# Optimization experiments

Hardware: AMD Instinct MI355X
Metric: run time of the kernel (lower is better)

## Reference

```python
import math
import jax, jax.numpy as jnp
from jax import lax

D_MODEL = 1024
BATCH = 4
SEQ = 4096
DEPTH = 2
DEC_BATCH = 32
DEC_SEQ = 2048

GRID_W = 64
N_BRANCH = 3
BRANCH_WIDTH = D_MODEL // 2
ROPE_THETA = 10000.0
EPS = 1e-6
NEG = -1e30
A_QK_DIM = 64
A_V_DIM = 2 * A_QK_DIM
A_HEADS = BRANCH_WIDTH // A_V_DIM
A_QK_WIDTH = 2 * A_HEADS * A_QK_DIM
Q_BLOCK = 128
B_HEAD_DIM = 64
B_HEADS = BRANCH_WIDTH // B_HEAD_DIM
NA_KH = 8
NA_KW = 16
C_GROUPS = ((128, 1), (512, 4), (2048, 16))
C_HEAD_DIM = 128
C_HEADS_PER_GROUP = BRANCH_WIDTH // C_HEAD_DIM
C_HEADS = len(C_GROUPS) * C_HEADS_PER_GROUP
C_QKV_WIDTH = C_HEADS * C_HEAD_DIM
C_QBLOCK = 64
COL_A_Q = 0
COL_A_K = COL_A_Q + A_QK_WIDTH
COL_A_V = COL_A_K + A_QK_WIDTH
COL_B_Q = COL_A_V + BRANCH_WIDTH
COL_B_K = COL_B_Q + BRANCH_WIDTH
COL_B_V = COL_B_K + BRANCH_WIDTH
COL_C_Q = COL_B_V + BRANCH_WIDTH
COL_C_K = COL_C_Q + C_QKV_WIDTH
COL_C_V = COL_C_K + C_QKV_WIDTH
COL_Z = COL_C_V + C_QKV_WIDTH
COL_G = COL_Z + N_BRANCH * BRANCH_WIDTH
IN_WIDTH = COL_G + N_BRANCH * D_MODEL


def rms_norm(x, g):
    xf = x.astype(jnp.float32)
    y = xf * lax.rsqrt(jnp.mean(xf * xf, axis=-1, keepdims=True) + EPS) * g.astype(jnp.float32)
    return y.astype(x.dtype)


def rope_tables(S, d):
    inv = ROPE_THETA ** (-jnp.arange(0, d, 2, dtype=jnp.float32) / d)
    ang = jnp.arange(S, dtype=jnp.float32)[:, None] * inv[None, :]
    return jnp.cos(ang), jnp.sin(ang)


def apply_rope(x, cos, sin):
    half = x.shape[-1] // 2
    xf = x.astype(jnp.float32)
    x1, x2 = xf[..., :half], xf[..., half:]
    return jnp.concatenate([x1 * cos - x2 * sin, x2 * cos + x1 * sin], axis=-1).astype(x.dtype)


def split_heads(t, n, d):
    B, S, _ = t.shape
    return t.reshape(B, S, n, d).transpose(0, 2, 1, 3)


def merge_heads(t):
    B, H, S, d = t.shape
    return t.transpose(0, 2, 1, 3).reshape(B, S, H * d)


def diff_attention(q, k, v, lam):
    B, H, _, S, dq = q.shape
    nblk = S // Q_BLOCK
    scale = dq ** -0.5
    q_blocks = q.reshape(B, H, 2, nblk, Q_BLOCK, dq).transpose(3, 0, 1, 2, 4, 5)

    def block(qb):
        s = jnp.einsum('bhmqd,bhmkd->bhmqk', qb, k).astype(jnp.float32) * scale
        p = jax.nn.softmax(s, axis=-1)
        w = p[:, :, 0] - lam * p[:, :, 1]
        return jnp.einsum('bhqk,bhkd->bhqd', w.astype(v.dtype), v)

    o = lax.map(block, q_blocks)
    return o.transpose(1, 2, 0, 3, 4).reshape(B, H, S, v.shape[-1])


def neighborhood_attention(q, k, v, rpb):
    B, H, S, d = q.shape
    rows = S // GRID_W
    kh = min(NA_KH, rows)
    scale = d ** -0.5
    q = q.reshape(B, H, rows, GRID_W, d)
    k = k.reshape(B, H, rows, GRID_W, d)
    v = v.reshape(B, H, rows, GRID_W, d)
    qc = jnp.arange(GRID_W)
    kc = jnp.arange(GRID_W)
    cs = jnp.clip(qc - NA_KW // 2, 0, GRID_W - NA_KW)
    col_ok = (kc[None, :] >= cs[:, None]) & (kc[None, :] < cs[:, None] + NA_KW)
    col_off = jnp.clip(kc[None, :] - qc[:, None], -(NA_KW - 1), NA_KW - 1) + NA_KW - 1
    rpb_cols = rpb.astype(jnp.float32)[:, :, col_off]

    def row(r):
        rs = jnp.clip(r - kh // 2, 0, rows - kh)
        qr = lax.dynamic_index_in_dim(q, r, axis=2, keepdims=False)
        kr = lax.dynamic_slice_in_dim(k, rs, kh, axis=2)
        vr = lax.dynamic_slice_in_dim(v, rs, kh, axis=2)
        row_off = rs + jnp.arange(kh) - r + NA_KH - 1
        bias = rpb_cols[:, row_off].transpose(0, 2, 1, 3)
        s = jnp.einsum('bhqd,bhrkd->bhqrk', qr, kr).astype(jnp.float32) * scale + bias[None]
        s = jnp.where(col_ok[:, None, :], s, NEG)
        p = jax.nn.softmax(s, axis=(-2, -1))
        return jnp.einsum('bhqrk,bhrkd->bhqd', p.astype(v.dtype), vr)

    o = lax.map(row, jnp.arange(rows))
    return o.transpose(1, 2, 0, 3, 4).reshape(B, H, S, d)


def dilated_group(q, k, v, window, dil):
    B, H, S, d = q.shape
    L = S // dil
    hw = window // (2 * dil)
    scale = d ** -0.5

    def sub(t):
        return t.reshape(B, H, L, dil, d).transpose(0, 1, 3, 2, 4)

    qs, ks, vs = sub(q), sub(k), sub(v)
    nb = -(-L // C_QBLOCK)
    Lp = nb * C_QBLOCK
    span = C_QBLOCK + 2 * hw
    qs = jnp.pad(qs, ((0, 0), (0, 0), (0, 0), (0, Lp - L), (0, 0)))
    kv_pad = ((0, 0), (0, 0), (0, 0), (hw, Lp - L + hw), (0, 0))
    ks = jnp.pad(ks, kv_pad)
    vs = jnp.pad(vs, kv_pad)
    qi = jnp.arange(C_QBLOCK)
    kj = jnp.arange(span)
    band = jnp.abs(kj[None, :] - hw - qi[:, None]) <= hw

    def blk(b):
        start = b * C_QBLOCK
        q_b = lax.dynamic_slice_in_dim(qs, start, C_QBLOCK, axis=3)
        k_b = lax.dynamic_slice_in_dim(ks, start, span, axis=3)
        v_b = lax.dynamic_slice_in_dim(vs, start, span, axis=3)
        key_idx = start + kj - hw
        ok = band & ((key_idx >= 0) & (key_idx < L))[None, :]
        s = jnp.einsum('bhrqd,bhrkd->bhrqk', q_b, k_b).astype(jnp.float32) * scale
        s = jnp.where(ok, s, NEG)
        m = jnp.max(s, axis=-1, keepdims=True)
        e = jnp.exp(s - m)
        den = jnp.sum(e, axis=-1, keepdims=True)
        o = jnp.einsum('bhrqk,bhrkd->bhrqd', (e / den).astype(v_b.dtype), v_b)
        return o, (m + jnp.log(den))[..., 0]

    o, lse = lax.map(blk, jnp.arange(nb))
    o = o.transpose(1, 2, 3, 0, 4, 5).reshape(B, H, dil, Lp, d)[:, :, :, :L]
    lse = lse.transpose(1, 2, 3, 0, 4).reshape(B, H, dil, Lp)[:, :, :, :L]
    o = o.transpose(0, 1, 3, 2, 4).reshape(B, H, S, d)
    lse = lse.transpose(0, 1, 3, 2).reshape(B, H, S)
    return o, lse


def dilated_mixture(q, k, v):
    outs, lses = [], []
    for g, (window, dil) in enumerate(C_GROUPS):
        sl = slice(g * C_HEADS_PER_GROUP, (g + 1) * C_HEADS_PER_GROUP)
        o, lse = dilated_group(q[:, sl], k[:, sl], v[:, sl], window, dil)
        outs.append(o)
        lses.append(lse)
    alpha = jax.nn.softmax(jnp.stack(lses, axis=0), axis=0)
    y = jnp.einsum('gbhs,gbhsd->bhsd', alpha, jnp.stack(outs, axis=0).astype(jnp.float32))
    return y.astype(q.dtype)


def encoder_layer(x, c, layer_idx, cos_a, sin_a, cos_c, sin_c, ln_g, w_ada, b_ada, w_in,
                  qn_a, kn_a, lam_q1, lam_k1, lam_q2, lam_k2, subln_a, qn_b, kn_b, rpb_b,
                  qn_c, kn_c, w_br, w_out):
    B, S, _ = x.shape
    mod = jax.nn.silu(c) @ w_ada + b_ada
    shift, scale, gate = jnp.split(mod, 3, axis=-1)
    h = rms_norm(x, ln_g) * (1.0 + scale[:, None, :]) + shift[:, None, :]

    def cols(lo, width):
        return h @ w_in[:, lo:lo + width]

    qa = cols(COL_A_Q, A_QK_WIDTH).reshape(B, S, A_HEADS, 2, A_QK_DIM).transpose(0, 2, 3, 1, 4)
    ka = cols(COL_A_K, A_QK_WIDTH).reshape(B, S, A_HEADS, 2, A_QK_DIM).transpose(0, 2, 3, 1, 4)
    va = split_heads(cols(COL_A_V, BRANCH_WIDTH), A_HEADS, A_V_DIM)
    qa = apply_rope(rms_norm(qa, qn_a), cos_a, sin_a)
    ka = apply_rope(rms_norm(ka, kn_a), cos_a, sin_a)
    lam_init = 0.8 - 0.6 * math.exp(-0.3 * layer_idx)
    f32 = jnp.float32
    lam = (jnp.exp(jnp.sum(lam_q1.astype(f32) * lam_k1.astype(f32)))
           - jnp.exp(jnp.sum(lam_q2.astype(f32) * lam_k2.astype(f32))) + lam_init)
    ya = diff_attention(qa, ka, va, lam)
    ya = merge_heads(rms_norm(ya, subln_a) * (1.0 - lam_init))

    qb = rms_norm(split_heads(cols(COL_B_Q, BRANCH_WIDTH), B_HEADS, B_HEAD_DIM), qn_b)
    kb = rms_norm(split_heads(cols(COL_B_K, BRANCH_WIDTH), B_HEADS, B_HEAD_DIM), kn_b)
    vb = split_heads(cols(COL_B_V, BRANCH_WIDTH), B_HEADS, B_HEAD_DIM)
    yb = merge_heads(neighborhood_attention(qb, kb, vb, rpb_b))

    qc = apply_rope(rms_norm(split_heads(cols(COL_C_Q, C_QKV_WIDTH), C_HEADS, C_HEAD_DIM), qn_c), cos_c, sin_c)
    kc = apply_rope(rms_norm(split_heads(cols(COL_C_K, C_QKV_WIDTH), C_HEADS, C_HEAD_DIM), kn_c), cos_c, sin_c)
    vc = split_heads(cols(COL_C_V, C_QKV_WIDTH), C_HEADS, C_HEAD_DIM)
    yc = merge_heads(dilated_mixture(qc, kc, vc))

    merged = None
    for i, y_i in enumerate((ya, yb, yc)):
        z = cols(COL_Z + i * BRANCH_WIDTH, BRANCH_WIDTH)
        g = cols(COL_G + i * D_MODEL, D_MODEL)
        u = jax.nn.sigmoid(g) * ((y_i * jax.nn.silu(z)) @ w_br[i])
        merged = u if merged is None else merged + u
    out = merged @ w_out
    return x + gate[:, None, :] * out


def setup_inputs(seed: int = 0) -> dict:
    key = jax.random.key(seed)
    ks = jax.random.split(key, 22)
    f32 = jnp.float32

    def nrm(k, shape, s):
        return jax.random.normal(k, shape, f32) * s

    def gain(k, shape):
        return 1.0 + 0.02 * jax.random.normal(k, shape, f32)

    return {
        'x_prompt': nrm(ks[0], (BATCH, SEQ, D_MODEL), 1.0),
        'x_sample': nrm(ks[1], (DEC_BATCH, DEC_SEQ, D_MODEL), 1.0),
        'c_prompt': nrm(ks[2], (BATCH, D_MODEL), 1.0),
        'c_sample': nrm(ks[3], (DEC_BATCH, D_MODEL), 1.0),
        'ln_g': gain(ks[4], (DEPTH, D_MODEL)),
        'w_ada': nrm(ks[5], (DEPTH, D_MODEL, 3 * D_MODEL), D_MODEL ** -0.5),
        'b_ada': nrm(ks[6], (DEPTH, 3 * D_MODEL), 0.02),
        'w_in': nrm(ks[7], (DEPTH, D_MODEL, IN_WIDTH), D_MODEL ** -0.5),
        'qn_a': gain(ks[8], (DEPTH, A_QK_DIM)),
        'kn_a': gain(ks[9], (DEPTH, A_QK_DIM)),
# ... rest of the reference not shown
```

## Files before the change

kernel.hip:

```cpp
#include <hip/hip_runtime.h>
#include <hip/hip_cooperative_groups.h>
#include <cstdio>
#include <cstdint>
namespace cg = cooperative_groups;
__device__ __forceinline__ int otid() { int t = threadIdx.x; asm volatile("" : "+v"(t)); return t; }
namespace pg8 {
#define PG8_LAS __attribute__((address_space(3)))
typedef unsigned short bf16_t;
typedef short bf16x8 __attribute__((ext_vector_type(8)));
typedef float f32x4 __attribute__((ext_vector_type(4)));
typedef unsigned u32x4 __attribute__((ext_vector_type(4)));
constexpr int BM = 256, BK = 64, HALF = 128, HTB = HALF * BK * 2  , STAGE_BYTES = 8 * HTB, NXCD = 8, WGM = 8;

__host__ __device__ __forceinline__ int lds_byte(int r, int c) { const int st = (r >> 4) * 2 + (c >> 5), rr = r & 15, cc = c & 31, ob = rr * 64 + cc * 2; return st * 1024 + (ob ^ (((ob >> 9) & 1) << 5)); }
__host__ __device__ __forceinline__ void stage_rc(int b, int& R, int& C) { const int st = b / 1024, sb = b % 1024, swz = sb ^ (((sb >> 9) & 1) << 5); R = (st >> 1) * 16 + swz / 64; C = (st & 1) * 32 + (swz % 64) / 2; }
__host__ __device__ __forceinline__ int perm32(int rho) { const int n = rho >> 4, i = rho & 15; return 8 * (i >> 2) + 4 * n + (i & 3); }

struct Unit { int pm, pn; };
struct Gemm { const bf16_t* A; const bf16_t* Bt; int M, N, K, lda; };

struct StaticOrder {
    int nM, nN, nwg, G, c;
    __host__ __device__ void init(int M, int N, int G_, int c_) { nM = M / BM; nN = N / BM; nwg = nM * nN; G = G_; c = c_; }
    __host__ __device__ bool next(int i, Unit& u) const {
// ... 330 lines not shown
        pa.x = pk2(a[0], a[1]); pa.y = pk2(a[2], a[3]); pb.x = pk2(b[0], b[1]); pb.y = pk2(b[2], b[3]);
    }
    __device__ __forceinline__ void operator()(const f32x4 (&acc)[2][2][4][2], const pg8::Unit& u, int wr, int wc, int fr, int fq) const {
        const int pn = u.pn, ty = tile_type(pn);
        const int rl0 = wr * 64 + fr;
        const size_t rowg0 = (size_t)u.pm * 256 + rl0;
        if (ty == 1 || ty == 2) {
            const bool isq = (ty == 1) ? (pn < 2) : (pn < 8);
            const float* g = gtab + ((ty == 1 ? 0 : 2) + (isq ? 0 : 1)) * 128 + 8 * fq;
            const float qs = isq ? 0.125f * LOG2E : 1.f;
            bf16_t* pb = P + rowg0 * NIN + pn * 256 + 64 * wc + 8 * fq;
#pragma unroll
            for (int ai = 0; ai < 2; ++ai)
#pragma unroll
                for (int m = 0; m < 4; ++m) {
                    float ss = dot4(acc[ai][0][m][0]) + dot4(acc[ai][0][m][1]) + dot4(acc[ai][1][m][0]) + dot4(acc[ai][1][m][1]);
                    ss += __shfl_xor(ss, 16); ss += __shfl_xor(ss, 32);
                    const float rs = rsqrtf(ss * (1.f / 64.f) + EPS) * qs;
                    const int roff = ai * 128 + m * 16;
                    const int gq = row0 + (int)rowg0 + roff; const int pos = gq & (seq_len_of(gq) - 1);
                    const float* cp = cosA + pos * 32 + 8 * fq; const float* sp = sinA + pos * 32 + 8 * fq;
                    u32x2 pa0, pb0, pa1, pb1;
                    piece(acc[ai][0][m][0], acc[ai][1][m][0], rs, g, g + 32, cp, sp, ty == 1, pa0, pb0);
                    piece(acc[ai][0][m][1], acc[ai][1][m][1], rs, g + 4, g + 36, cp + 4, sp + 4, ty == 1, pa1, pb1);
                    *(u32x4*)(pb + (size_t)roff * NIN) = (u32x4){pa0.x, pa0.y, pa1.x, pa1.y};
                    *(u32x4*)(pb + (size_t)roff * NIN + 32) = (u32x4){pb0.x, pb0.y, pb1.x, pb1.y};
                    __builtin_amdgcn_sched_barrier(0);
                }
        } else if (ty == 3) {
            const bool isq = pn < 18;
            const float qs = isq ? 0.08838834764831845f * LOG2E : 1.f;
            const int hh = wc >> 1, w0 = wc & 1;
#pragma unroll
            for (int ai = 0; ai < 2; ++ai)
#pragma unroll
                for (int m = 0; m < 4; ++m) {
                    float ss = dot4(acc[ai][0][m][0]) + dot4(acc[ai][0][m][1]) + dot4(acc[ai][1][m][0]) + dot4(acc[ai][1][m][1]);
                    ss += __shfl_xor(ss, 16); ss += __shfl_xor(ss, 32);
                    if (fq == 0) xch[(ai * 128 + m * 16 + rl0) * 4 + wc] = ss;
                    __builtin_amdgcn_sched_barrier(0);
                }
            __syncthreads();
            const int dlo = 32 * w0 + 8 * fq;
            const float* g = gtab + (isq ? 4 : 5) * 128 + dlo;
            bf16_t* pb = P + rowg0 * NIN + pn * 256 + 128 * hh + dlo;
#pragma unroll
            for (int ai = 0; ai < 2; ++ai)
#pragma unroll
                for (int m = 0; m < 4; ++m) {
                    const int roff = ai * 128 + m * 16;
                    const f32x2 t2 = *(LAS const f32x2*)(xch + (roff + rl0) * 4 + 2 * hh);
                    const float rs = rsqrtf((t2[0] + t2[1]) * (1.f / 128.f) + EPS) * qs;
                    const int gq = row0 + (int)rowg0 + roff; const int pos = gq & (seq_len_of(gq) - 1);
                    const float* cp = cosC + pos * 64 + dlo; const float* sp = sinC + pos * 64 + dlo;
                    u32x2 pa0, pb0, pa1, pb1;
                    piece(acc[ai][0][m][0], acc[ai][1][m][0], rs, g, g + 64, cp, sp, true, pa0, pb0);
                    piece(acc[ai][0][m][1], acc[ai][1][m][1], rs, g + 4, g + 68, cp + 4, sp + 4, true, pa1, pb1);
                    *(u32x4*)(pb + (size_t)roff * NIN) = (u32x4){pa0.x, pa0.y, pa1.x, pa1.y};
                    *(u32x4*)(pb + (size_t)roff * NIN + 64) = (u32x4){pb0.x, pb0.y, pb1.x, pb1.y};
                    __builtin_amdgcn_sched_barrier(0);
                }
        } else {
            bf16_t* pb = P + rowg0 * NIN + pn * 256 + 32 * wc + 8 * fq;
#pragma unroll
            for (int ai = 0; ai < 2; ++ai)
#pragma unroll
                for (int m = 0; m < 4; ++m)
#pragma unroll
                    for (int bj = 0; bj < 2; ++bj) {
                        f32x4 v0 = acc[ai][bj][m][0], v1 = acc[ai][bj][m][1];
                        if (ty == 4) {
#pragma unroll
                            for (int e = 0; e < 4; ++e) { v0[e] = siluf_(v0[e]); v1[e] = siluf_(v1[e]); }
                        } else if (ty == 5) {
#pragma unroll
                            for (int e = 0; e < 4; ++e) { v0[e] = sigmoidf_(v0[e]); v1[e] = sigmoidf_(v1[e]); }
                        }
                        *(u32x4*)(pb + (size_t)(ai * 128 + m * 16) * NIN + bj * 128) = pack8(v0, v1);
                        __builtin_amdgcn_sched_barrier(0);
                    }
        }
    }
};

struct BrOrder {
    int G, c, ntile;
    __device__ __forceinline__ bool next(int i, pg8::Unit& u) const {
        const int tk = i / 3, br = i - 3 * tk, tile = c + tk * G; if (tile >= ntile) return false;
        u.pm = (tile >> 2) + br * (TCMAX / 256); u.pn = (tile & 3) + br * 4; return true;
    }
    __device__ __forceinline__ void a_ready(const pg8::Unit&) const {}
    __device__ __forceinline__ void done(const pg8::Unit&) const {}
};

struct EpiBr {
    static constexpr bool PERM = true, AFTER_DRAIN = false;
    bf16_t* P;
    __device__ __forceinline__ void operator()(const f32x4 (&acc)[2][2][4][2], const pg8::Unit& u, int wr, int wc, int fr, int fq) const {
        const int br = u.pm >> 7, pm = u.pm & 127, pn = u.pn & 3;
        const size_t row0 = (size_t)pm * 256 + wr * 64 + fr; const int col0 = pn * 256 + 32 * wc + 8 * fq;
#pragma unroll
        for (int ai = 0; ai < 2; ++ai)
#pragma unroll
            for (int m = 0; m < 4; ++m)
#pragma unroll
                for (int bj = 0; bj < 2; ++bj) {
                    const size_t row = row0 + ai * 128 + m * 16; const int col = col0 + bj * 128;
                    const u32x4 sg = *(const u32x4*)(P + row * NIN + COL_G + br * 1024 + col);
                    f32x4 v0 = acc[ai][bj][m][0], v1 = acc[ai][bj][m][1];
                    v0[0] *= bflo(sg.x); v0[1] *= bfhi(sg.x); v0[2] *= bflo(sg.y); v0[3] *= bfhi(sg.y);
                    v1[0] *= bflo(sg.z); v1[1] *= bfhi(sg.z); v1[2] *= bflo(sg.w); v1[3] *= bfhi(sg.w);
                    float* mt = (float*)(P + row * NIN + 1024) + col;
                    if (br > 0) { v0 += *(const f32x4*)mt; v1 += *(const f32x4*)(mt + 4); }
                    if (br < 2) { *(f32x4*)mt = v0; *(f32x4*)(mt + 4) = v1; }
                    else *(u32x4*)(P + row * NIN + col) = pack8(v0, v1);
                }
    }
};

struct EpiOut {
    static constexpr bool PERM = true, AFTER_DRAIN = false;
    const float* xp; const float* xs; float* out; const float* mod_l; int row0, layer;
    __device__ __forceinline__ void operator()(const f32x4 (&acc)[2][2][4][2], const pg8::Unit& u, int wr, int wc, int fr, int fq) const {
        const int g0 = row0 + u.pm * 256 + wr * 64 + fr; const int col0 = u.pn * 256 + 32 * wc + 8 * fq;
#pragma unroll
        for (int ai = 0; ai < 2; ++ai)
#pragma unroll
            for (int m = 0; m < 4; ++m) {
                const int g = g0 + ai * 128 + m * 16;
                const float* gt = mod_l + (size_t)seq_of(g) * 3072 + 2048;
                const float* xr = (layer == 0) ? ((g < NPROMPT) ? xp + (size_t)g * DM : xs + (size_t)(g - NPROMPT) * DM) : out + (size_t)g * DM;
                float* orow = out + (size_t)g * DM;
#pragma unroll
                for (int bj = 0; bj < 2; ++bj) {
                    const int col = col0 + bj * 128;
                    const f32x4 g0v = *(const f32x4*)(gt + col), g1v = *(const f32x4*)(gt + col + 4);
                    const f32x4 x0 = *(const f32x4*)(xr + col), x1 = *(const f32x4*)(xr + col + 4);
                    *(f32x4*)(orow + col) = x0 + g0v * acc[ai][bj][m][0];
                    *(f32x4*)(orow + col + 4) = x1 + g1v * acc[ai][bj][m][1];
                }
            }
    }
};

struct AttnCtx { const bf16_t* P; bf16_t* T; bf16_t* OC; float* LSE; const float* subln; const float* rpb; float lam, oml; int row0, n; };

__device__ __forceinline__ int crow(int i, int h) { return (i & 3) + 8 * (i >> 2) + 4 * h; }
__device__ __forceinline__ s16x4 vtr(LAS const unsigned char* p) { return __builtin_bit_cast(s16x4, __builtin_amdgcn_ds_read_tr16_b64_v4i16((LAS v4i16_t*)p)); }
#define MFMA32(a, b, c) __builtin_amdgcn_mfma_f32_32x32x16_bf16((a), (b), (c), 0, 0, 0)
#define DS_TR16(dst, addr, off) asm volatile("ds_read_b64_tr_b16 %0, %1 offset:%c2" : "=&v"(dst) : "v"(addr), "i"(off) : "memory")
#define DS_RD128(dst, addr, off) asm volatile("ds_read_b128 %0, %1 offset:%c2" : "=&v"(dst) : "v"(addr), "i"(off) : "memory")
#define LGKM0() asm volatile("s_waitcnt lgkmcnt(0)" ::: "memory")
#define SBAR() __builtin_amdgcn_sched_barrier(0)

template <int DQK, int DV, int MODE>
__device__ __forceinline__ void attn_item(LAS unsigned char* lds, int item, const AttnCtx& cx) {
    constexpr int KP = DQK * 2 + 16, VP = DV * 2 + 64, KBY = 64 * KP, VBY = 64 * VP, HB = KBY + VBY;
    constexpr int NQF = DQK / 16, NDV = DV / 32, NKP = DQK / 32, NVP = DV / 32, KPR = DQK / 8, VPR = DV / 8;
    static_assert(4 * HB + 4096 <= LDS_BYTES, "attention LDS");
    const int tid = otid(), lane = tid & 63, wave = __builtin_amdgcn_readfirstlane(tid >> 6), hf = wave >> 2, wq = wave & 3, r = lane & 31, h = lane >> 5, th = tid & 255;
    const bf16_t* __restrict__ P = cx.P;
    int head, tok0, seqbase, qcol, kcol, vcol, ntiles, qtok, S;
    int na_rows = 0, na_rs0 = 0, na_rq = 0, na_cq = 0, na_rsq = 0, na_csq = 0;
    int c_dlog = 0, c_rho = 0, c_l0 = 0, c_L = 0, c_lq = 0;
    if (MODE == 0) {
        head = item & 3; tok0 = (item >> 2) * 128; S = seq_len_of(cx.row0 + tok0); seqbase = ((cx.row0 + tok0) & ~(S - 1)) - cx.row0;
        qcol = COL_A_Q + head * 128 + hf * 64; kcol = COL_A_K + head * 128 + hf * 64; vcol = COL_A_V + head * 128; ntiles = S >> 6;
        qtok = tok0 + 32 * wq + r;
    } else if (MODE == 1) {
        const int unit = item * 2 + hf; head = unit & 7; tok0 = (unit >> 3) * 128; S = seq_len_of(cx.row0 + tok0); seqbase = ((cx.row0 + tok0) & ~(S - 1)) - cx.row0;
        qcol = COL_B_Q + head * 64; kcol = COL_B_K + head * 64; vcol = COL_B_V + head * 64; ntiles = 9;
        qtok = tok0 + 32 * wq + r;
        na_rows = S >> 6; const int r0 = (tok0 - seqbase) >> 6; na_rs0 = min(max(r0 - 4, 0), na_rows - 8);
        na_rq = r0 + (wq >> 1); na_cq = 32 * (wq & 1) + r; na_rsq = min(max(na_rq - 4, 0), na_rows - 8); na_csq = min(max(na_cq - 8, 0), 48);
    } else {
        const int unit = item * 2 + hf; head = unit % 12; const int blk = unit / 12; tok0 = blk * 128; S = seq_len_of(cx.row0 + tok0); seqbase = ((cx.row0 + tok0) & ~(S - 1)) - cx.row0;
        qcol = COL_C_Q + head * 128; kcol = COL_C_K + head * 128; vcol = COL_C_V + head * 128; ntiles = 4;
        c_dlog = 2 * (head >> 2); const int b = (tok0 - seqbase) >> 7; c_rho = b & ((1 << c_dlog) - 1); c_l0 = (b >> c_dlog) * 128; c_L = S >> c_dlog;
        c_lq = c_l0 + 32 * wq + r; qtok = seqbase + (c_lq << c_dlog) + c_rho;
    }
    auto ktok = [&](int j, int kr) -> int {
        if (MODE == 0) return seqbase + 64 * j + kr;
        if (MODE == 1) return seqbase + min(na_rs0 + j, na_rows - 1) * 64 + kr;
        const int lk = min(max(c_l0 - 64 + 64 * j + kr, 0), c_L - 1); return seqbase + (lk << c_dlog) + c_rho;
    };
    const bool loadV = !(MODE == 0 && hf == 1);
    u32x4 kreg[NKP], vreg[NVP];
    auto gload = [&](int j) {
#pragma unroll
        for (int i = 0; i < NKP; ++i) { const int pid = th + 256 * i, row = pid / KPR, cp = pid % KPR; kreg[i] = *(const u32x4*)(P + (size_t)ktok(j, row) * NIN + kcol + cp * 8); }
        if (loadV) {
#pragma unroll
            for (int i = 0; i < NVP; ++i) { const int pid = th + 256 * i, row = pid / VPR, cp = pid % VPR; vreg[i] = *(const u32x4*)(P + (size_t)ktok(j, row) * NIN + vcol + cp * 8); }
        }
    };
    auto lstore = [&](int b) {
        LAS unsigned char* base = lds + (b * 2 + hf) * HB;
#pragma unroll
        for (int i = 0; i < NKP; ++i) { const int pid = th + 256 * i, row = pid / KPR, cp = pid % KPR; *(LAS u32x4*)(base + row * KP + cp * 16) = kreg[i]; }
        if (loadV) {
#pragma unroll
            for (int i = 0; i < NVP; ++i) { const int pid = th + 256 * i, row = pid / VPR, cp = pid % VPR; *(LAS u32x4*)(base + KBY + row * VP + cp * 16) = vreg[i]; }
        }
    };
    LAS float* biasL = (LAS float*)(lds + 4 * HB) + hf * 512;
    gload(0);
    bf16x8 qf[NQF];
#pragma unroll
    for (int ks = 0; ks < NQF; ++ks) qf[ks] = *(const bf16x8*)(P + (size_t)qtok * NIN + qcol + 16 * ks + 8 * h);
    if (MODE == 1) { for (int i = th; i < 465; i += 256) biasL[i] = cx.rpb[head * 465 + i] * LOG2E; }
    lstore(0);
    f32x16 O[NDV];
#pragma unroll
    for (int d = 0; d < NDV; ++d)
#pragma unroll
        for (int i = 0; i < 16; ++i) O[d][i] = 0.f;
    float mrun = NEGBIG, lrun = 0.f;
#pragma unroll
    for (int ks = 0; ks < NQF; ++ks) asm volatile("" : "+v"(qf[ks]));
    __syncthreads();
    const int q4 = (lane & 15) >> 2, p4 = lane & 3, rblk = (lane >> 4) & 1;
    for (int j = 0; j < ntiles; ++j) {
        if (j + 1 < ntiles) gload(j + 1);
        bool active = true;
        if (MODE == 1) { const int rk = na_rs0 + j; active = (rk >= na_rsq) && (rk < na_rsq + 8); }
        if (MODE == 2) { const int lk0 = c_l0 - 64 + 64 * j; active = ((wq < 2) ? (j <= 2) : (j >= 1)) && (lk0 + 63 >= 0) && (lk0 < c_L); }
        if (active) {
            LAS const unsigned char* Kb = lds + ((j & 1) * 2 + hf) * HB;
            LAS const unsigned char* Vb = lds + ((j & 1) * 2 + (MODE == 0 ? 0 : hf)) * HB + KBY;
            f32x16 s0, s1;
#pragma unroll
            for (int i = 0; i < 16; ++i) { s0[i] = 0.f; s1[i] = 0.f; }
            const unsigned kaddr = (unsigned)(size_t)Kb + r * KP + 16 * h;
            const unsigned vaddr = (unsigned)(size_t)Vb + (4 * h + q4) * VP + (16 * rblk + 4 * p4) * 2;
            bf16x8 kfr[2][4];
#define K_ISSUE(b, kb) do { DS_RD128(kfr[b][0], kaddr, (2 * (kb)) * 32); DS_RD128(kfr[b][1], kaddr, 32 * KP + (2 * (kb)) * 32); \
                            DS_RD128(kfr[b][2], kaddr, (2 * (kb) + 1) * 32); DS_RD128(kfr[b][3], kaddr, 32 * KP + (2 * (kb) + 1) * 32); } while (0)
            s16x4 vlo[2][4], vhi[2][4];
#define V_ISSUE(b, d) do { _Pragma("unroll") for (int k4 = 0; k4 < 4; ++k4) { DS_TR16(vlo[b][k4], vaddr, (16 * k4) * VP + (d) * 64); DS_TR16(vhi[b][k4], vaddr, (16 * k4 + 8) * VP + (d) * 64); } } while (0)
            K_ISSUE(0, 0);
#pragma unroll
            for (int kb = 0; kb < NQF / 2; ++kb) {
                LGKM0(); SBAR();
                s0 = MFMA32(kfr[kb & 1][0], qf[2 * kb], s0); s1 = MFMA32(kfr[kb & 1][1], qf[2 * kb], s1);
                s0 = MFMA32(kfr[kb & 1][2], qf[2 * kb + 1], s0); s1 = MFMA32(kfr[kb & 1][3], qf[2 * kb + 1], s1);
                SBAR();
                if (kb + 1 < NQF / 2) K_ISSUE((kb + 1) & 1, kb + 1); else V_ISSUE(0, 0);
            }
            if (MODE == 1) {
                const int rk = na_rs0 + j; const int bbase = (rk - na_rq + 7) * 31 + 15 - na_cq;
#pragma unroll
                for (int i = 0; i < 16; ++i) {
                    const int ck0 = crow(i, h), ck1 = ck0 + 32;
                    const bool v0 = (ck0 >= na_csq) && (ck0 < na_csq + 16), v1 = (ck1 >= na_csq) && (ck1 < na_csq + 16);
                    const float b0 = biasL[v0 ? bbase + ck0 : 0], b1 = biasL[v1 ? bbase + ck1 : 0];
                    s0[i] = v0 ? s0[i] + b0 : NEGBIG; s1[i] = v1 ? s1[i] + b1 : NEGBIG;
                }
            }
            if (MODE == 2) {
                const int lk0 = c_l0 - 64 + 64 * j;
#pragma unroll
                for (int i = 0; i < 16; ++i) {
                    const int lka = lk0 + crow(i, h), lkb = lka + 32;
                    const bool v0 = (lka >= 0) && (lka < c_L) && (abs(lka - c_lq) <= 64), v1 = (lkb >= 0) && (lkb < c_L) && (abs(lkb - c_lq) <= 64);
                    s0[i] = v0 ? s0[i] : NEGBIG; s1[i] = v1 ? s1[i] : NEGBIG;
                }
            }
            float mx = fmaxf(s0[0], s1[0]);
#pragma unroll
            for (int i = 1; i < 16; ++i) mx = fmaxf(mx, fmaxf(s0[i], s1[i]));
            { auto rr = __builtin_amdgcn_permlane32_swap(__float_as_uint(mx), __float_as_uint(mx), false, false); mx = fmaxf(__uint_as_float(rr[0]), __uint_as_float(rr[1])); }
            const float mn = fmaxf(mrun, mx), alpha = fast_exp2(mrun - mn);
            const bool moved = __builtin_amdgcn_ballot_w64(mn > mrun) != 0ull;
            mrun = mn;
            float ps = 0.f;
#pragma unroll
            for (int i = 0; i < 16; ++i) { s0[i] = fast_exp2(s0[i] - mn); s1[i] = fast_exp2(s1[i] - mn); ps += s0[i] + s1[i]; }
            lrun = lrun * alpha + ps;
            if (moved) {
#pragma unroll
                for (int d = 0; d < NDV; ++d)
#pragma unroll
                    for (int i = 0; i < 16; ++i) O[d][i] *= alpha;
            }
            bf16x8 pa[2][2];
            { u32x4 w;
              w.x = pk2(s0[0], s0[1]); w.y = pk2(s0[2], s0[3]); w.z = pk2(s0[4], s0[5]); w.w = pk2(s0[6], s0[7]); pa[0][0] = __builtin_bit_cast(bf16x8, w);
              w.x = pk2(s0[8], s0[9]); w.y = pk2(s0[10], s0[11]); w.z = pk2(s0[12], s0[13]); w.w = pk2(s0[14], s0[15]); pa[0][1] = __builtin_bit_cast(bf16x8, w);
              w.x = pk2(s1[0], s1[1]); w.y = pk2(s1[2], s1[3]); w.z = pk2(s1[4], s1[5]); w.w = pk2(s1[6], s1[7]); pa[1][0] = __builtin_bit_cast(bf16x8, w);
              w.x = pk2(s1[8], s1[9]); w.y = pk2(s1[10], s1[11]); w.z = pk2(s1[12], s1[13]); w.w = pk2(s1[14], s1[15]); pa[1][1] = __builtin_bit_cast(bf16x8, w); }
#pragma unroll
            for (int d = 0; d < NDV; ++d) {
                LGKM0(); SBAR();
#pragma unroll
                for (int k4 = 0; k4 < 4; ++k4) {
                    const bf16x8 vf = __builtin_shufflevector(vlo[d & 1][k4], vhi[d & 1][k4], 0, 1, 2, 3, 4, 5, 6, 7);
                    O[d] = MFMA32(vf, pa[k4 >> 1][k4 & 1], O[d]);
                }
                SBAR();
                if (d + 1 < NDV) V_ISSUE((d + 1) & 1, d + 1);
            }
#undef K_ISSUE
#undef V_ISSUE
        }
        if (j + 1 < ntiles) lstore((j + 1) & 1);
        __syncthreads();
    }
    const float lt = lrun + __shfl_xor(lrun, 32);
    const float inv = 1.f / lt;
    if (MODE == 0) {
        LAS float* X = (LAS float*)lds;
        if (hf == 1) {
#pragma unroll
            for (int d = 0; d < NDV; ++d)
#pragma unroll
                for (int g4 = 0; g4 < 4; ++g4) {
                    f32x4 v = {O[d][4 * g4] * inv, O[d][4 * g4 + 1] * inv, O[d][4 * g4 + 2] * inv, O[d][4 * g4 + 3] * inv};
                    *(LAS f32x4*)(X + (32 * wq + r) * 132 + 32 * d + 8 * g4 + 4 * h) = v;
                }
        }
        __syncthreads();
        if (hf == 0) {
            float ss = 0.f;
#pragma unroll
            for (int d = 0; d < NDV; ++d)
#pragma unroll
                for (int g4 = 0; g4 < 4; ++g4) {
                    const f32x4 o2 = *(LAS const f32x4*)(X + (32 * wq + r) * 132 + 32 * d + 8 * g4 + 4 * h);
#pragma unroll
                    for (int e = 0; e < 4; ++e) { const float o = O[d][4 * g4 + e] * inv - cx.lam * o2[e]; O[d][4 * g4 + e] = o; ss += o * o; }
                }
            ss += __shfl_xor(ss, 32);
            const float rstd = rsqrtf(ss * (1.f / 128.f) + EPS) * cx.oml;
#pragma unroll
            for (int d = 0; d < NDV; ++d)
#pragma unroll
                for (int g4 = 0; g4 < 4; ++g4) {
                    const int dv = 32 * d + 8 * g4 + 4 * h;
                    const f32x4 gn = *(const f32x4*)(cx.subln + dv);
                    const u32x2 sz = *(const u32x2*)(P + (size_t)qtok * NIN + COL_Z + head * 128 + dv);
                    u32x2 o;
                    o.x = pk2(O[d][4 * g4] * rstd * gn[0] * bflo(sz.x), O[d][4 * g4 + 1] * rstd * gn[1] * bfhi(sz.x));
                    o.y = pk2(O[d][4 * g4 + 2] * rstd * gn[2] * bflo(sz.y), O[d][4 * g4 + 3] * rstd * gn[3] * bfhi(sz.y));
                    *(u32x2*)(cx.T + (size_t)qtok * 512 + head * 128 + dv) = o;
                }
        }
        __syncthreads();
    } else if (MODE == 1) {
#pragma unroll
        for (int d = 0; d < NDV; ++d)
#pragma unroll
            for (int g4 = 0; g4 < 4; ++g4) {
                const int dv = 32 * d + 8 * g4 + 4 * h;
                const u32x2 sz = *(const u32x2*)(P + (size_t)qtok * NIN + COL_Z + 512 + head * 64 + dv);
                u32x2 o;
                o.x = pk2(O[d][4 * g4] * inv * bflo(sz.x), O[d][4 * g4 + 1] * inv * bfhi(sz.x));
                o.y = pk2(O[d][4 * g4 + 2] * inv * bflo(sz.y), O[d][4 * g4 + 3] * inv * bfhi(sz.y));
                *(u32x2*)(cx.T + (size_t)TCMAX * 512 + (size_t)qtok * 512 + head * 64 + dv) = o;
            }
    } else {
#pragma unroll
        for (int d = 0; d < NDV; ++d)
#pragma unroll
            for (int g4 = 0; g4 < 4; ++g4) {
                const int dv = 32 * d + 8 * g4 + 4 * h;
                u32x2 o; o.x = pk2(O[d][4 * g4] * inv, O[d][4 * g4 + 1] * inv); o.y = pk2(O[d][4 * g4 + 2] * inv, O[d][4 * g4 + 3] * inv);
                *(u32x2*)(cx.OC + (size_t)qtok * 1536 + head * 128 + dv) = o;
            }
        if (h == 0) cx.LSE[(size_t)qtok * 12 + head] = mrun + __log2f(lt);
    }
}

__device__ __forceinline__ void phase_attn(LAS unsigned char* lds, const AttnCtx& cx) {
    const int G = gridDim.x, c = blockIdx.x, nb = cx.n >> 7;
    for (int it = c; it < nb * 4; it += G) attn_item<64, 128, 0>(lds, it, cx);
    for (int it = c; it < nb * 6; it += G) attn_item<128, 128, 2>(lds, it, cx);
    for (int it = c; it < nb * 4; it += G) attn_item<64, 64, 1>(lds, it, cx);
}

__device__ __forceinline__ void phase_cmix(const bf16_t* __restrict__ P, const bf16_t* __restrict__ OC, const float* __restrict__ LSE, bf16_t* T2, int n) {
#pragma unroll 4
    for (int idx = blockIdx.x * NTHR + otid(); idx < n * 64; idx += gridDim.x * NTHR) {
        const int tok = idx >> 6, c8 = idx & 63, hh = c8 >> 4, dv = (c8 & 15) * 8;
        const float l0 = LSE[(size_t)tok * 12 + hh], l1 = LSE[(size_t)tok * 12 + 4 + hh], l2 = LSE[(size_t)tok * 12 + 8 + hh];
        const float mx = fmaxf(l0, fmaxf(l1, l2));
        float w0 = fast_exp2(l0 - mx), w1 = fast_exp2(l1 - mx), w2 = fast_exp2(l2 - mx);
        const float iw = 1.f / (w0 + w1 + w2); w0 *= iw; w1 *= iw; w2 *= iw;
        const u32x4 a = *(const u32x4*)(OC + (size_t)tok * 1536 + hh * 128 + dv), b = *(const u32x4*)(OC + (size_t)tok * 1536 + (4 + hh) * 128 + dv),
                    c = *(const u32x4*)(OC + (size_t)tok * 1536 + (8 + hh) * 128 + dv), z = *(const u32x4*)(P + (size_t)tok * NIN + COL_Z + 1024 + hh * 128 + dv);
        u32x4 o;
        o.x = pk2((w0 * bflo(a.x) + w1 * bflo(b.x) + w2 * bflo(c.x)) * bflo(z.x), (w0 * bfhi(a.x) + w1 * bfhi(b.x) + w2 * bfhi(c.x)) * bfhi(z.x));
        o.y = pk2((w0 * bflo(a.y) + w1 * bflo(b.y) + w2 * bflo(c.y)) * bflo(z.y), (w0 * bfhi(a.y) + w1 * bfhi(b.y) + w2 * bfhi(c.y)) * bfhi(z.y));
        o.z = pk2((w0 * bflo(a.z) + w1 * bflo(b.z) + w2 * bflo(c.z)) * bflo(z.z), (w0 * bfhi(a.z) + w1 * bfhi(b.z) + w2 * bfhi(c.z)) * bfhi(z.z));
        o.w = pk2((w0 * bflo(a.w) + w1 * bflo(b.w) + w2 * bflo(c.w)) * bflo(z.w), (w0 * bfhi(a.w) + w1 * bfhi(b.w) + w2 * bfhi(c.w)) * bfhi(z.w));
        *(u32x4*)(T2 + (size_t)tok * 512 + hh * 128 + dv) = o;
    }
}

#define XB_TMO      128
#define XB_XCNT(j)  (256  + 64 * (j))
#define XB_XSUB(j)  (1280 + 64 * (j))
#define XB_XGEN(j)  (2304 + 64 * (j))
#define XB_TOP      3328
#define XB_TOPGEN   3392
#define XCD_BAR_WORDS 3456
#define XB_SPIN_CAP (1u << 18)

__device__ __forceinline__ unsigned xb_ld(unsigned* p)              { return __hip_atomic_load(p, __ATOMIC_RELAXED, __HIP_MEMORY_SCOPE_AGENT); }
__device__ __forceinline__ unsigned xb_add(unsigned* p, unsigned v) { return __hip_atomic_fetch_add(p, v, __ATOMIC_RELAXED, __HIP_MEMORY_SCOPE_AGENT); }
__device__ __forceinline__ unsigned xb_xcc_id() { return (unsigned)__builtin_amdgcn_s_getreg((3 << 11) | 20) & 0xFu; }
#define XB_SPIN(cond, bar) do { unsigned _sp = 0; while (cond) { __builtin_amdgcn_s_sleep(1); \
    if ((++_sp & 255u) == 0u) { if (xb_ld(&(bar)[XB_TMO])) break; if (_sp > XB_SPIN_CAP) { atomicAdd(&(bar)[XB_TMO], 1u); break; } } } } while (0)

struct XcdBarrier {
    unsigned* bar; unsigned x;
    volatile LAS unsigned* st;
};

__device__ __forceinline__ XcdBarrier xcd_barrier_post(unsigned* bar, volatile LAS unsigned* st) {
    XcdBarrier b; b.bar = bar; b.x = xb_xcc_id(); b.st = st;
    if (threadIdx.x == 0) (void)xb_add(&bar[XB_XCNT(b.x)], 1u);
    return b;
}
__device__ __forceinline__ void xcd_barrier_complete(unsigned* bar, unsigned x, unsigned& nloc, unsigned& nx) {
    const unsigned G = gridDim.x * gridDim.y * gridDim.z;
    unsigned sum, cnt, mine, sp = 0u;
    for (;;) {
        sum = 0u; cnt = 0u; mine = 0u;
#pragma unroll
        for (unsigned j = 0; j < 16; ++j) { const unsigned c = xb_ld(&bar[XB_XCNT(j)]); sum += c; cnt += (c > 0u) ? 1u : 0u; mine = (j == x) ? c : mine; }
        if (sum == G) break;
        __builtin_amdgcn_s_sleep(1);
        if ((++sp & 255u) == 0u) { if (xb_ld(&bar[XB_TMO])) break; if (sp > XB_SPIN_CAP) { atomicAdd(&bar[XB_TMO], 1u); break; } }
    }
    nloc = mine > 0u ? mine : 1u; nx = cnt > 0u ? cnt : 1u;
}

__device__ __forceinline__ void xcd_barrier(const XcdBarrier& b) {
    asm volatile("s_waitcnt vmcnt(0)" ::: "memory");
    __syncthreads();
    if (threadIdx.x == 0) {
        unsigned* bar = b.bar;
        __builtin_amdgcn_s_waitcnt(0);
        unsigned nloc = b.st[0], nx = b.st[1];
        if (nloc == 0u) { xcd_barrier_complete(bar, b.x, nloc, nx); b.st[0] = nloc; b.st[1] = nx; }
        const unsigned old = xb_add(&bar[XB_XSUB(b.x)], 1u);
        const unsigned gen = old / nloc;
        if (old + 1u == (gen + 1u) * nloc) {
            __builtin_amdgcn_fence(__ATOMIC_RELEASE, "agent");
            asm volatile("s_waitcnt vmcnt(0)" ::: "memory");
            const unsigned og = xb_add(&bar[XB_TOP], 1u);
            const unsigned tg = og / nx;
            if (og + 1u == (tg + 1u) * nx) xb_add(&bar[XB_TOPGEN], 1u);
            else XB_SPIN(xb_ld(&bar[XB_TOPGEN]) == tg, bar);
            __builtin_amdgcn_fence(__ATOMIC_ACQUIRE, "agent");
            xb_add(&bar[XB_XGEN(b.x)], 1u);
            asm volatile("s_waitcnt vmcnt(0)" ::: "memory");
        } else {
            XB_SPIN(xb_ld(&bar[XB_XGEN(b.x)]) == gen, bar);
            __builtin_amdgcn_fence(__ATOMIC_ACQUIRE, "agent");
            asm volatile("s_waitcnt vmcnt(0)" ::: "memory");
        }
    }
    __syncthreads();
}

#ifndef ONE_LAUNCH
#define ONE_LAUNCH 1
#endif

__global__ void __launch_bounds__(NTHR, 2) mega(Params p) {
    extern __shared__ __attribute__((aligned(16))) unsigned char lds_raw[];
    LAS unsigned char* lds = (LAS unsigned char*)lds_raw;
    unsigned char* ws = p.ws;
    volatile LAS unsigned* bst = (volatile LAS unsigned*)(lds + LDS_BYTES - 16);
    if (threadIdx.x < 2) bst[threadIdx.x] = 0u;
    __syncthreads();
    XcdBarrier bar; bar.bar = (unsigned*)(ws + WS_BAR); bar.x = 0; bar.st = bst;
    if (p.ph_hi - p.ph_lo > 1) bar = xcd_barrier_post((unsigned*)(ws + WS_BAR), bst);
    bf16_t* P = (bf16_t*)(ws + WS_P); bf16_t* T = (bf16_t*)(ws + WS_T); bf16_t* H = T; bf16_t* OC = (bf16_t*)(ws + WS_OC); float* LSE = (float*)(ws + WS_LSE);
    for (int ph = p.ph_lo; ph < p.ph_hi; ++ph) {
        if (ph > p.ph_lo) { if (ph == 1) cg::this_grid().sync(); else xcd_barrier(bar); }
        if (ph == 0) { phase_pre(p, lds); phase_prew(p, lds, 0); continue; }
        if (ph == 1) { phase_h(p, 0, 0, H); continue; }
        if (ph == 17) { phase_prew(p, lds, 1); phase_h(p, 0, 1, H); continue; }
        const int l = (ph > 17) ? 1 : 0, q = ph - (l ? 18 : 2), c = q / 5, k = q - c * 5;
        const int row0 = chunk_row0(c), n = chunk_rows(c);
        const float* mod_l = (const float*)(ws + WS_MOD) + (size_t)l * NSEQ * 3072;
        if (k == 0) {
            pg8::Gemm g{H, (const bf16_t*)(ws + WS_WIN), n, NIN, DM, DM};
            pg8::StaticOrder So; So.init(n, NIN, (int)gridDim.x, (int)blockIdx.x);
            EpiIn E{P, (const float*)(ws + WS_COSA), (const float*)(ws + WS_SINA), (const float*)(ws + WS_COSC), (const float*)(ws + WS_SINC),
                    (const float*)(ws + WS_GAIN) + l * 6 * 128, row0, (LAS float*)(lds + XCH_OFF)};
            pg8::gemm_phase<EpiIn, pg8::StaticOrder, true, true>(lds, g, So, E);
        } else if (k == 1) {
            const float* L = (const float*)(ws + WS_LAM);
            AttnCtx cx{P, T, OC, LSE, p.in[14] + l * 128, p.in[17] + (size_t)l * 8 * 465, L[l], L[2 + l], row0, n};
            phase_attn(lds, cx);
        } else if (k == 2) {
            phase_cmix(P, OC, LSE, T + (size_t)2 * TCMAX * 512, n);
        } else if (k == 3) {
            pg8::Gemm g{T, (const bf16_t*)(ws + WS_WBR), 3 * TCMAX, 3072, 512, 512};
            BrOrder So{(int)gridDim.x, (int)blockIdx.x, (n >> 8) * 4};
            EpiBr E{P};
            pg8::gemm_phase<EpiBr, BrOrder, true, true>(lds, g, So, E);
        } else {
            pg8::Gemm g{P, (const bf16_t*)(ws + WS_WOUT), n, DM, DM, NIN};
            pg8::StaticOrder So; So.init(n, DM, (int)gridDim.x, (int)blockIdx.x);
            EpiOut E{p.in[0], p.in[1], p.out, mod_l, row0, l};
            pg8::gemm_phase<EpiOut, pg8::StaticOrder, true, true>(lds, g, So, E);
            if (c < 2) phase_h(p, c + 1, l, H);
        }
    }
}

extern "C" void kernel_launch(void* const* d_in, const int* in_sizes, int n_in, void* d_out, int out_size, void* d_ws, size_t ws_size, hipStream_t stream) {
    static int grid = 0;
    if (grid == 0) {
        if (n_in != 22 || ws_size < WS_END) { fprintf(stderr, "kernel_launch: unexpected n_in %d / ws_size %zu (need %zu)\n", n_in, ws_size, (size_t)WS_END); grid = -1; return; }
        int dev = 0, cus = 0, per_cu = 0;
        (void)hipGetDevice(&dev); (void)hipDeviceGetAttribute(&cus, hipDeviceAttributeMultiprocessorCount, dev);
        if (hipFuncSetAttribute((const void*)mega, hipFuncAttributeMaxDynamicSharedMemorySize, LDS_BYTES) != hipSuccess) { fprintf(stderr, "kernel_launch: hipFuncSetAttribute failed\n"); grid = -1; return; }
// ... 23 lines not shown
```

Baseline: 10.08 ms.

## Pipeline attention K/V via direct global-to-LDS ring and lazy softmax rescaling

```diff
diff --git a/kernel.hip b/kernel.hip
--- a/kernel.hip
+++ b/kernel.hip
@@ -506,12 +506,20 @@
 #define DS_RD128(dst, addr, off) asm volatile("ds_read_b128 %0, %1 offset:%c2" : "=&v"(dst) : "v"(addr), "i"(off) : "memory")
 #define LGKM0() asm volatile("s_waitcnt lgkmcnt(0)" ::: "memory")
 #define SBAR() __builtin_amdgcn_sched_barrier(0)
+__device__ __forceinline__ float max3f(float a, float b, float c) { float r; asm("v_max3_f32 %0, %1, %2, %3" : "=v"(r) : "v"(a), "v"(b), "v"(c)); return r; }
+__device__ __forceinline__ void wait_vm(int n) {
+    switch (n) {
+#define WV(k) case k: asm volatile("s_waitcnt vmcnt(" #k ")" ::: "memory"); break;
+        WV(1) WV(2) WV(3) WV(4) WV(5) WV(6) WV(7) WV(8) WV(9) WV(10) WV(12) WV(14) WV(15) WV(16) WV(18) WV(20)
+#undef WV
+        default: asm volatile("s_waitcnt vmcnt(0)" ::: "memory"); break;
+    }
+}
 
 template <int DQK, int DV, int MODE>
 __device__ __forceinline__ void attn_item(LAS unsigned char* lds, int item, const AttnCtx& cx) {
     constexpr int KP = DQK * 2 + 16, VP = DV * 2 + 64, KBY = 64 * KP, VBY = 64 * VP, HB = KBY + VBY;
     constexpr int NQF = DQK / 16, NDV = DV / 32, NKP = DQK / 32, NVP = DV / 32, KPR = DQK / 8, VPR = DV / 8;
-    static_assert(4 * HB + 4096 <= LDS_BYTES, "attention LDS");
     const int tid = otid(), lane = tid & 63, wave = __builtin_amdgcn_readfirstlane(tid >> 6), hf = wave >> 2, wq = wave & 3, r = lane & 31, h = lane >> 5, th = tid & 255;
     const bf16_t* __restrict__ P = cx.P;
     int head, tok0, seqbase, qcol, kcol, vcol, ntiles, qtok, S;
@@ -539,67 +547,100 @@
         const int lk = min(max(c_l0 - 64 + 64 * j + kr, 0), c_L - 1); return seqbase + (lk << c_dlog) + c_rho;
     };
     const bool loadV = !(MODE == 0 && hf == 1);
-    u32x4 kreg[NKP], vreg[NVP];
-    auto gload = [&](int j) {
-#pragma unroll
-        for (int i = 0; i < NKP; ++i) { const int pid = th + 256 * i, row = pid / KPR, cp = pid % KPR; kreg[i] = *(const u32x4*)(P + (size_t)ktok(j, row) * NIN + kcol + cp * 8); }
-        if (loadV) {
-#pragma unroll
-            for (int i = 0; i < NVP; ++i) { const int pid = th + 256 * i, row = pid / VPR, cp = pid % VPR; vreg[i] = *(const u32x4*)(P + (size_t)ktok(j, row) * NIN + vcol + cp * 8); }
+    constexpr int NST = (MODE == 0) ? 4 : ((MODE == 1) ? 3 : 2);
+    constexpr bool LAGOK = (MODE != 2);
+    constexpr int DIST = LAGOK ? NST - 2 : NST - 1;
+    const bool lag = LAGOK && (hf == 1);
+    constexpr int SB = (MODE == 0) ? (2 * KBY + VBY) : (2 * HB);
+    constexpr int KCH = KBY / 1024, VCH = VBY / 1024, LPWMAX = (KCH + VCH + 3) / 4;
+    static_assert(KBY % 1024 == 0 && VBY % 1024 == 0 && NST * SB + (MODE == 1 ? 4096 : 0) <= LDS_BYTES - 16, "attention LDS ring");
+    const int koff = (MODE == 0) ? hf * KBY : hf * HB, voff = (MODE == 0) ? 2 * KBY : hf * HB + KBY;
+    const int nchh = KCH + (loadV ? VCH : 0);
+    const int n_w = (nchh - wq + 3) >> 2;
+    auto issue = [&](int j) {
+        const int sbase = (j % NST) * SB;
+#pragma unroll
+        for (int i = 0; i < LPWMAX; ++i) {
+            const int cid = wq + 4 * i;
+            if (cid < nchh) {
+                const bool isv = cid >= KCH; const int lc = isv ? cid - KCH : cid;
+                const int pc = lc * 64 + lane, ppr = isv ? VP / 16 : KP / 16, row = pc / ppr, cp = pc - row * ppr;
+                if (cp < (isv ? DV / 8 : DQK / 8)) {
+                    const bf16_t* src = P + (size_t)ktok(j, row) * NIN + (isv ? vcol : kcol) + cp * 8;
+                    __builtin_amdgcn_global_load_lds((const unsigned*)src, (LAS unsigned*)(lds + sbase + (isv ? voff : koff) + lc * 1024), 16, 0, 0);
+                }
+            }
         }
     };
-    auto lstore = [&](int b) {
-        LAS unsigned char* base = lds + (b * 2 + hf) * HB;
-#pragma unroll
-        for (int i = 0; i < NKP; ++i) { const int pid = th + 256 * i, row = pid / KPR, cp = pid % KPR; *(LAS u32x4*)(base + row * KP + cp * 16) = kreg[i]; }
-        if (loadV) {
-#pragma unroll
-            for (int i = 0; i < NVP; ++i) { const int pid = th + 256 * i, row = pid / VPR, cp = pid % VPR; *(LAS u32x4*)(base + KBY + row * VP + cp * 16) = vreg[i]; }
-        }
-    };
-    LAS float* biasL = (LAS float*)(lds + 4 * HB) + hf * 512;
-    gload(0);
+    LAS float* biasL = (LAS float*)(lds + NST * SB) + hf * 512;
+#pragma unroll
+    for (int j0 = 0; j0 < DIST; ++j0) if (j0 < ntiles) issue(j0);
     bf16x8 qf[NQF];
 #pragma unroll
     for (int ks = 0; ks < NQF; ++ks) qf[ks] = *(const bf16x8*)(P + (size_t)qtok * NIN + qcol + 16 * ks + 8 * h);
     if (MODE == 1) { for (int i = th; i < 465; i += 256) biasL[i] = cx.rpb[head * 465 + i] * LOG2E; }
-    lstore(0);
     f32x16 O[NDV];
 #pragma unroll
     for (int d = 0; d < NDV; ++d)
 #pragma unroll
         for (int i = 0; i < 16; ++i) O[d][i] = 0.f;
-    float mrun = NEGBIG, lrun = 0.f;
+    float mhat = 0.f; bool first = true;
+    f32x16 negm, Lacc;
+#pragma unroll
+    for (int i = 0; i < 16; ++i) { negm[i] = 0.f; Lacc[i] = 0.f; }
+    const bf16x8 ones8 = {(short)0x3F80, (short)0x3F80, (short)0x3F80, (short)0x3F80, (short)0x3F80, (short)0x3F80, (short)0x3F80, (short)0x3F80};
+    constexpr float THR = 6.f;
 #pragma unroll
     for (int ks = 0; ks < NQF; ++ks) asm volatile("" : "+v"(qf[ks]));
-    __syncthreads();
+    if (MODE == 1) __syncthreads();
     const int q4 = (lane & 15) >> 2, p4 = lane & 3, rblk = (lane >> 4) & 1;
+    bf16x8 pa[2][2];
+    s16x4 vlo[2][4], vhi[2][4];
+#define V_ISSUE(va, b, d) do { _Pragma("unroll") for (int k4 = 0; k4 < 4; ++k4) { DS_TR16(vlo[b][k4], va, (16 * k4) * VP + (d) * 64); DS_TR16(vhi[b][k4], va, (16 * k4 + 8) * VP + (d) * 64); } } while (0)
+    auto do_pv = [&](unsigned va, bool preissued) {
+        if (!preissued) V_ISSUE(va, 0, 0);
+#pragma unroll
+        for (int k4 = 0; k4 < 4; ++k4) Lacc = MFMA32(ones8, pa[k4 >> 1][k4 & 1], Lacc);
+#pragma unroll
+        for (int d = 0; d < NDV; ++d) {
+            LGKM0(); SBAR();
+#pragma unroll
+            for (int k4 = 0; k4 < 4; ++k4) {
+                const bf16x8 vf = __builtin_shufflevector(vlo[d & 1][k4], vhi[d & 1][k4], 0, 1, 2, 3, 4, 5, 6, 7);
+                O[d] = MFMA32(vf, pa[k4 >> 1][k4 & 1], O[d]);
+            }
+            SBAR();
+            if (d + 1 < NDV) V_ISSUE(va, (d + 1) & 1, d + 1);
+        }
+    };
+    bool pv_pending = false; unsigned pv_va = 0u;
     for (int j = 0; j < ntiles; ++j) {
-        if (j + 1 < ntiles) gload(j + 1);
+        wait_vm(n_w * min(DIST - 1, ntiles - 1 - j));
+        __builtin_amdgcn_s_barrier();
+        SBAR();
+        if (j + DIST < ntiles) issue(j + DIST);
+        if (pv_pending) { do_pv(pv_va, false); pv_pending = false; }
         bool active = true;
         if (MODE == 1) { const int rk = na_rs0 + j; active = (rk >= na_rsq) && (rk < na_rsq + 8); }
         if (MODE == 2) { const int lk0 = c_l0 - 64 + 64 * j; active = ((wq < 2) ? (j <= 2) : (j >= 1)) && (lk0 + 63 >= 0) && (lk0 < c_L); }
         if (active) {
-            LAS const unsigned char* Kb = lds + ((j & 1) * 2 + hf) * HB;
-            LAS const unsigned char* Vb = lds + ((j & 1) * 2 + (MODE == 0 ? 0 : hf)) * HB + KBY;
+            LAS const unsigned char* Kb = lds + (j % NST) * SB + koff;
+            LAS const unsigned char* Vb = lds + (j % NST) * SB + voff;
             f32x16 s0, s1;
-#pragma unroll
-            for (int i = 0; i < 16; ++i) { s0[i] = 0.f; s1[i] = 0.f; }
             const unsigned kaddr = (unsigned)(size_t)Kb + r * KP + 16 * h;
             const unsigned vaddr = (unsigned)(size_t)Vb + (4 * h + q4) * VP + (16 * rblk + 4 * p4) * 2;
             bf16x8 kfr[2][4];
 #define K_ISSUE(b, kb) do { DS_RD128(kfr[b][0], kaddr, (2 * (kb)) * 32); DS_RD128(kfr[b][1], kaddr, 32 * KP + (2 * (kb)) * 32); \
                             DS_RD128(kfr[b][2], kaddr, (2 * (kb) + 1) * 32); DS_RD128(kfr[b][3], kaddr, 32 * KP + (2 * (kb) + 1) * 32); } while (0)
-            s16x4 vlo[2][4], vhi[2][4];
-#define V_ISSUE(b, d) do { _Pragma("unroll") for (int k4 = 0; k4 < 4; ++k4) { DS_TR16(vlo[b][k4], vaddr, (16 * k4) * VP + (d) * 64); DS_TR16(vhi[b][k4], vaddr, (16 * k4 + 8) * VP + (d) * 64); } } while (0)
             K_ISSUE(0, 0);
 #pragma unroll
             for (int kb = 0; kb < NQF / 2; ++kb) {
                 LGKM0(); SBAR();
-                s0 = MFMA32(kfr[kb & 1][0], qf[2 * kb], s0); s1 = MFMA32(kfr[kb & 1][1], qf[2 * kb], s1);
+                if (kb == 0) { s0 = MFMA32(kfr[0][0], qf[0], negm); s1 = MFMA32(kfr[0][1], qf[0], negm); }
+                else { s0 = MFMA32(kfr[kb & 1][0], qf[2 * kb], s0); s1 = MFMA32(kfr[kb & 1][1], qf[2 * kb], s1); }
                 s0 = MFMA32(kfr[kb & 1][2], qf[2 * kb + 1], s0); s1 = MFMA32(kfr[kb & 1][3], qf[2 * kb + 1], s1);
                 SBAR();
-                if (kb + 1 < NQF / 2) K_ISSUE((kb + 1) & 1, kb + 1); else V_ISSUE(0, 0);
+                if (kb + 1 < NQF / 2) K_ISSUE((kb + 1) & 1, kb + 1); else if (!lag) V_ISSUE(vaddr, 0, 0);
             }
             if (MODE == 1) {
                 const int rk = na_rs0 + j; const int bbase = (rk - na_rq + 7) * 31 + 15 - na_cq;
@@ -620,48 +661,45 @@
                     s0[i] = v0 ? s0[i] : NEGBIG; s1[i] = v1 ? s1[i] : NEGBIG;
                 }
             }
-            float mx = fmaxf(s0[0], s1[0]);
-#pragma unroll
-            for (int i = 1; i < 16; ++i) mx = fmaxf(mx, fmaxf(s0[i], s1[i]));
-            { auto rr = __builtin_amdgcn_permlane32_swap(__float_as_uint(mx), __float_as_uint(mx), false, false); mx = fmaxf(__uint_as_float(rr[0]), __uint_as_float(rr[1])); }
-            const float mn = fmaxf(mrun, mx), alpha = fast_exp2(mrun - mn);
-            const bool moved = __builtin_amdgcn_ballot_w64(mn > mrun) != 0ull;
-            mrun = mn;
-            float ps = 0.f;
-#pragma unroll
-            for (int i = 0; i < 16; ++i) { s0[i] = fast_exp2(s0[i] - mn); s1[i] = fast_exp2(s1[i] - mn); ps += s0[i] + s1[i]; }
-            lrun = lrun * alpha + ps;
-            if (moved) {
-#pragma unroll
-                for (int d = 0; d < NDV; ++d)
-#pragma unroll
-                    for (int i = 0; i < 16; ++i) O[d][i] *= alpha;
+            float mx = max3f(s0[0], s1[0], s0[1]);
+            mx = max3f(mx, s1[1], s0[2]);
+#pragma unroll
+            for (int i = 2; i < 15; ++i) mx = max3f(mx, s1[i], s0[i + 1]);
+            mx = fmaxf(mx, s1[15]);
+            { auto rr = __builtin_amdgcn_permlane32_swap(__float_as_uint(mx), __float_as_uint(mx), false, false); mx = max3f(__uint_as_float(rr[0]), __uint_as_float(rr[1]), __uint_as_float(rr[0])); }
+            if (first || __builtin_amdgcn_ballot_w64(mx > THR) != 0ull) {
+                const float delta = first ? mx : fmaxf(mx, 0.f), alpha = fast_exp2(-delta);
+#pragma unroll
+                for (int i = 0; i < 16; ++i) { s0[i] -= delta; s1[i] -= delta; }
+                if (!first) {
+#pragma unroll
+                    for (int d = 0; d < NDV; ++d)
+#pragma unroll
+                        for (int i = 0; i < 16; ++i) O[d][i] *= alpha;
+#pragma unroll
+                    for (int i = 0; i < 16; ++i) Lacc[i] *= alpha;
+                }
+                mhat += delta;
+#pragma unroll
+                for (int i = 0; i < 16; ++i) negm[i] = -mhat;
+                first = false;
             }
-            bf16x8 pa[2][2];
+#pragma unroll
+            for (int i = 0; i < 16; ++i) { s0[i] = fast_exp2(s0[i]); s1[i] = fast_exp2(s1[i]); }
             { u32x4 w;
               w.x = pk2(s0[0], s0[1]); w.y = pk2(s0[2], s0[3]); w.z = pk2(s0[4], s0[5]); w.w = pk2(s0[6], s0[7]); pa[0][0] = __builtin_bit_cast(bf16x8, w);
               w.x = pk2(s0[8], s0[9]); w.y = pk2(s0[10], s0[11]); w.z = pk2(s0[12], s0[13]); w.w = pk2(s0[14], s0[15]); pa[0][1] = __builtin_bit_cast(bf16x8, w);
               w.x = pk2(s1[0], s1[1]); w.y = pk2(s1[2], s1[3]); w.z = pk2(s1[4], s1[5]); w.w = pk2(s1[6], s1[7]); pa[1][0] = __builtin_bit_cast(bf16x8, w);
               w.x = pk2(s1[8], s1[9]); w.y = pk2(s1[10], s1[11]); w.z = pk2(s1[12], s1[13]); w.w = pk2(s1[14], s1[15]); pa[1][1] = __builtin_bit_cast(bf16x8, w); }
-#pragma unroll
-            for (int d = 0; d < NDV; ++d) {
-                LGKM0(); SBAR();
-#pragma unroll
-                for (int k4 = 0; k4 < 4; ++k4) {
-                    const bf16x8 vf = __builtin_shufflevector(vlo[d & 1][k4], vhi[d & 1][k4], 0, 1, 2, 3, 4, 5, 6, 7);
-                    O[d] = MFMA32(vf, pa[k4 >> 1][k4 & 1], O[d]);
-                }
-                SBAR();
-                if (d + 1 < NDV) V_ISSUE((d + 1) & 1, d + 1);
-            }
+            if (!lag) do_pv(vaddr, true); else { pv_pending = true; pv_va = vaddr; }
 #undef K_ISSUE
+        }
+    }
+    if (pv_pending) do_pv(pv_va, false);
 #undef V_ISSUE
-        }
-        if (j + 1 < ntiles) lstore((j + 1) & 1);
-        __syncthreads();
-    }
-    const float lt = lrun + __shfl_xor(lrun, 32);
+    const float lt = Lacc[0];
     const float inv = 1.f / lt;
+    __syncthreads();
     if (MODE == 0) {
         LAS float* X = (LAS float*)lds;
         if (hf == 1) {
@@ -721,7 +759,7 @@
                 u32x2 o; o.x = pk2(O[d][4 * g4] * inv, O[d][4 * g4 + 1] * inv); o.y = pk2(O[d][4 * g4 + 2] * inv, O[d][4 * g4 + 3] * inv);
                 *(u32x2*)(cx.OC + (size_t)qtok * 1536 + head * 128 + dv) = o;
             }
-        if (h == 0) cx.LSE[(size_t)qtok * 12 + head] = mrun + __log2f(lt);
+        if (h == 0) cx.LSE[(size_t)qtok * 12 + head] = mhat + __log2f(lt);
     }
 }
 
```

After: 9.881 ms. Within noise of the previous version (-1.9%).
